# Optimization experiments

Hardware: AMD Instinct MI355X
Metric: run time of the kernel (lower is better)

Reference implementation:

```python
"""Interleaved hybrid decoder trunk: 4 pre-RMSNorm residual layers cycling three causal token mixers.

Layer i uses token mixer (i mod 3) and is followed by a SwiGLU FFN:
  0: short gated convolution (LFM2-style)  y = W_out(B * conv3(C * h)), with [B|C|h] = x W_in
  1: Griffin recurrent block: GeLU gate branch * RG-LRU(conv4(x W_x)), associative scan over positions
  2: multi-head latent attention (DeepSeek-V3 style) with QK-norm and a shared decoupled rotary key
  3: short gated convolution (own parameters)
Inputs:  x (BATCH, SEQ, D_MODEL) float32, positions (BATCH, SEQ) int32, plus parameters
         stacked per mixer type (leading dim = number of layers using that mixer) or per layer.
Output:  residual stream (BATCH, SEQ, D_MODEL).
"""
import math
import jax, jax.numpy as jnp
from jax import lax

D_MODEL = 1024
BATCH = 8
SEQ = 4096
DEPTH = 4

N_MIXERS = 3
N_CONV_LAYERS = (DEPTH + 2) // 3
N_LRU_LAYERS = (DEPTH + 1) // 3
N_MLA_LAYERS = DEPTH // 3

CONV_WIDTH = 3

LRU_WIDTH = 1280
LRU_BLOCKS = 10
LRU_BLOCK_W = LRU_WIDTH // LRU_BLOCKS
LRU_CONV_WIDTH = 4
LRU_C = 8.0

MLA_HEADS = 8
Q_LORA_RANK = 384
KV_LORA_RANK = 256
QK_NOPE_DIM = 128
QK_ROPE_DIM = 64
V_HEAD_DIM = 128
ROPE_THETA = 10000.0
Q_BLOCK = 128

D_FF = ((8 * D_MODEL // 3 + 255) // 256) * 256

NORM_EPS = 1e-6


def rms_norm(x, g):
    xf = x.astype(jnp.float32)
    y = xf * lax.rsqrt(jnp.mean(xf * xf, axis=-1, keepdims=True) + NORM_EPS)
    return (y * g.astype(jnp.float32)).astype(x.dtype)


def causal_depthwise_conv(x, w):
    width, ch = w.shape
    return lax.conv_general_dilated(
        x, w[:, None, :].astype(x.dtype), window_strides=(1,),
        padding=[(width - 1, 0)], dimension_numbers=('NWC', 'WIO', 'NWC'),
        feature_group_count=ch)


def short_conv_mixer(xn, w_in, w_conv, w_out):
    b_gate, c_gate, h = jnp.split(xn @ w_in, 3, axis=-1)
    y = b_gate * causal_depthwise_conv(c_gate * h, w_conv)
    return y @ w_out


def rg_lru(xs, wa, ba, wx, bx, lam):
    bsz, seq, width = xs.shape
    xb = xs.reshape(bsz, seq, LRU_BLOCKS, LRU_BLOCK_W)
    r = jax.nn.sigmoid(jnp.einsum('bsnd,nde->bsne', xb, wa) + ba).reshape(bsz, seq, width)
    i = jax.nn.sigmoid(jnp.einsum('bsnd,nde->bsne', xb, wx) + bx).reshape(bsz, seq, width)
    log_a = LRU_C * r.astype(jnp.float32) * jax.nn.log_sigmoid(lam.astype(jnp.float32))
    a = jnp.exp(log_a)
    mult = jnp.sqrt(-jnp.expm1(2.0 * log_a))
    b = mult * (i * xs).astype(jnp.float32)

    def combine(left, right):
        a_l, b_l = left
        a_r, b_r = right
        return a_l * a_r, a_r * b_l + b_r

    _, h = lax.associative_scan(combine, (a, b), axis=1)
    return h.astype(xs.dtype)


def recurrent_mixer(xn, w_in, conv_w, conv_b, gate_a_w, gate_a_b, gate_x_w, gate_x_b, lam, w_out):
    gate_branch, rec_branch = jnp.split(xn @ w_in, 2, axis=-1)
    gate = jax.nn.gelu(gate_branch, approximate=True)
    rec = causal_depthwise_conv(rec_branch, conv_w) + conv_b
    h = rg_lru(rec, gate_a_w, gate_a_b, gate_x_w, gate_x_b, lam)
    return (gate * h) @ w_out


def apply_rope(t, cos, sin):
    half = t.shape[-1] // 2
    tf = t.astype(jnp.float32)
    t1, t2 = tf[..., :half], tf[..., half:]
    return jnp.concatenate([t1 * cos - t2 * sin, t2 * cos + t1 * sin], axis=-1).astype(t.dtype)


def mla_mixer(xn, cos, sin, w_down, q_norm, kv_norm, w_uq, w_ukv,
              qn_norm, qr_norm, kn_norm, kr_norm, w_o):
    bsz, seq, _ = xn.shape
    c = xn @ w_down
    c_q = c[..., :Q_LORA_RANK]
    c_kv = c[..., Q_LORA_RANK:Q_LORA_RANK + KV_LORA_RANK]
    k_rope = c[..., Q_LORA_RANK + KV_LORA_RANK:]

    q = (rms_norm(c_q, q_norm) @ w_uq).reshape(bsz, seq, MLA_HEADS, QK_NOPE_DIM + QK_ROPE_DIM)
    kv = (rms_norm(c_kv, kv_norm) @ w_ukv).reshape(bsz, seq, MLA_HEADS, QK_NOPE_DIM + V_HEAD_DIM)
    q_nope = rms_norm(q[..., :QK_NOPE_DIM], qn_norm)
    q_rope = apply_rope(rms_norm(q[..., QK_NOPE_DIM:], qr_norm), cos[:, :, None, :], sin[:, :, None, :])
    k_nope = rms_norm(kv[..., :QK_NOPE_DIM], kn_norm)
    v = kv[..., QK_NOPE_DIM:]
    k_rope = apply_rope(rms_norm(k_rope, kr_norm), cos, sin)

    scale = 1.0 / math.sqrt(QK_NOPE_DIM + QK_ROPE_DIM)
    n_blk = seq // Q_BLOCK

    def to_blocks(t):
        return t.reshape(bsz, n_blk, Q_BLOCK, *t.shape[2:]).transpose(1, 0, 2, 3, 4)

    k_idx = jnp.arange(seq)

    def attend(args):
        qn_b, qr_b, start = args
        s = (jnp.einsum('bqhd,bkhd->bhqk', qn_b, k_nope)
             + jnp.einsum('bqhr,bkr->bhqk', qr_b, k_rope)).astype(jnp.float32) * scale
        q_idx = start + jnp.arange(Q_BLOCK)
        mask = k_idx[None, :] <= q_idx[:, None]
        s = jnp.where(mask, s, jnp.finfo(jnp.float32).min)
        p = jax.nn.softmax(s, axis=-1).astype(v.dtype)
        return jnp.einsum('bhqk,bkhd->bqhd', p, v)

    starts = jnp.arange(n_blk, dtype=jnp.int32) * Q_BLOCK
    o = lax.map(attend, (to_blocks(q_nope), to_blocks(q_rope), starts))
    o = o.transpose(1, 0, 2, 3, 4).reshape(bsz, seq, MLA_HEADS * V_HEAD_DIM)
    return o @ w_o


def swiglu_ffn(xn, w_gu, w_down):
    gate, up = jnp.split(xn @ w_gu, 2, axis=-1)
    return (jax.nn.silu(gate) * up) @ w_down


def setup_inputs(seed: int = 0) -> dict:
    key = jax.random.key(seed)
    ks = iter(jax.random.split(key, 40))
    f32 = jnp.float32
    res = (2 * DEPTH) ** -0.5

    def nrm(shape, scale):
        return jax.random.normal(next(ks), shape, f32) * scale

    def gain(shape):
        return 1.0 + 0.05 * jax.random.normal(next(ks), shape, f32)

    x = jax.random.normal(next(ks), (BATCH, SEQ, D_MODEL), f32)
    offset = jax.random.randint(next(ks), (BATCH, 1), 0, 1024, dtype=jnp.int32)
    positions = offset + jnp.arange(SEQ, dtype=jnp.int32)[None, :]

    mix_norm = gain((DEPTH, D_MODEL))

    nA = N_CONV_LAYERS
    conv_w_in = nrm((nA, D_MODEL, 3 * D_MODEL), D_MODEL ** -0.5)
    conv_w = nrm((nA, CONV_WIDTH, D_MODEL), CONV_WIDTH ** -0.5)
    conv_w_out = nrm((nA, D_MODEL, D_MODEL), D_MODEL ** -0.5 * res)

    nB = N_LRU_LAYERS
    lru_w_in = nrm((nB, D_MODEL, 2 * LRU_WIDTH), D_MODEL ** -0.5)
    lru_conv_w = nrm((nB, LRU_CONV_WIDTH, LRU_WIDTH), LRU_CONV_WIDTH ** -0.5)
    lru_conv_b = nrm((nB, LRU_WIDTH), 0.01)
    lru_gate_a_w = nrm((nB, LRU_BLOCKS, LRU_BLOCK_W, LRU_BLOCK_W), LRU_BLOCK_W ** -0.5)
    lru_gate_a_b = nrm((nB, LRU_BLOCKS, LRU_BLOCK_W), 0.01)
    lru_gate_x_w = nrm((nB, LRU_BLOCKS, LRU_BLOCK_W, LRU_BLOCK_W), LRU_BLOCK_W ** -0.5)
    lru_gate_x_b = nrm((nB, LRU_BLOCKS, LRU_BLOCK_W), 0.01)
    a0 = jax.random.uniform(next(ks), (nB, LRU_WIDTH), f32, 0.9, 0.999)
    lru_lambda = jnp.log(a0) - jnp.log1p(-a0)
    lru_w_out = nrm((nB, LRU_WIDTH, D_MODEL), LRU_WIDTH ** -0.5 * res)

    nC = N_MLA_LAYERS
    mla_w_down = nrm((nC, D_MODEL, Q_LORA_RANK + KV_LORA_RANK + QK_ROPE_DIM), D_MODEL ** -0.5)
    mla_q_norm = gain((nC, Q_LORA_RANK))
    mla_kv_norm = gain((nC, KV_LORA_RANK))
    mla_w_uq = nrm((nC, Q_LORA_RANK, MLA_HEADS * (QK_NOPE_DIM + QK_ROPE_DIM)), Q_LORA_RANK ** -0.5)
    mla_w_ukv = nrm((nC, KV_LORA_RANK, MLA_HEADS * (QK_NOPE_DIM + V_HEAD_DIM)), KV_LORA_RANK ** -0.5)
    mla_qn_norm = gain((nC, QK_NOPE_DIM))
    mla_qr_norm = gain((nC, QK_ROPE_DIM))
    mla_kn_norm = gain((nC, QK_NOPE_DIM))
    mla_kr_norm = gain((nC, QK_ROPE_DIM))
    mla_w_o = nrm((nC, MLA_HEADS * V_HEAD_DIM, D_MODEL), (MLA_HEADS * V_HEAD_DIM) ** -0.5 * res)

    ffn_norm = gain((DEPTH, D_MODEL))
    ffn_w_gu = nrm((DEPTH, D_MODEL, 2 * D_FF), D_MODEL ** -0.5)
    ffn_w_down = nrm((DEPTH, D_FF, D_MODEL), D_FF ** -0.5 * res)

    return {'x': x, 'positions': positions, 'mix_norm': mix_norm,
            'conv_w_in': conv_w_in, 'conv_w': conv_w, 'conv_w_out': conv_w_out,
            'lru_w_in': lru_w_in, 'lru_conv_w': lru_conv_w, 'lru_conv_b': lru_conv_b,
            'lru_gate_a_w': lru_gate_a_w, 'lru_gate_a_b': lru_gate_a_b,
            'lru_gate_x_w': lru_gate_x_w, 'lru_gate_x_b': lru_gate_x_b,
            'lru_lambda': lru_lambda, 'lru_w_out': lru_w_out,
            'mla_w_down': mla_w_down, 'mla_q_norm': mla_q_norm, 'mla_kv_norm': mla_kv_norm,
            'mla_w_uq': mla_w_uq, 'mla_w_ukv': mla_w_ukv,
            'mla_qn_norm': mla_qn_norm, 'mla_qr_norm': mla_qr_norm,
            'mla_kn_norm': mla_kn_norm, 'mla_kr_norm': mla_kr_norm, 'mla_w_o': mla_w_o,
            'ffn_norm': ffn_norm, 'ffn_w_gu': ffn_w_gu, 'ffn_w_down': ffn_w_down}


def reference(x, positions, mix_norm, conv_w_in, conv_w, conv_w_out,
              lru_w_in, lru_conv_w, lru_conv_b, lru_gate_a_w, lru_gate_a_b,
              lru_gate_x_w, lru_gate_x_b, lru_lambda, lru_w_out,
              mla_w_down, mla_q_norm, mla_kv_norm, mla_w_uq, mla_w_ukv,
              mla_qn_norm, mla_qr_norm, mla_kn_norm, mla_kr_norm, mla_w_o,
              ffn_norm, ffn_w_gu, ffn_w_down):
    inv_freq = ROPE_THETA ** (-jnp.arange(0, QK_ROPE_DIM, 2, dtype=jnp.float32) / QK_ROPE_DIM)
    angle = positions.astype(jnp.float32)[..., None] * inv_freq
    cos, sin = jnp.cos(angle), jnp.sin(angle)

    h = x
    for i in range(DEPTH):
        kind, j = i % N_MIXERS, i // N_MIXERS
        xn = rms_norm(h, mix_norm[i])
        if kind == 0:
            y = short_conv_mixer(xn, conv_w_in[j], conv_w[j], conv_w_out[j])
        elif kind == 1:
            y = recurrent_mixer(xn, lru_w_in[j], lru_conv_w[j], lru_conv_b[j],
                                lru_gate_a_w[j], lru_gate_a_b[j], lru_gate_x_w[j],
                                lru_gate_x_b[j], lru_lambda[j], lru_w_out[j])
        else:
            y = mla_mixer(xn, cos, sin, mla_w_down[j], mla_q_norm[j], mla_kv_norm[j],
                          mla_w_uq[j], mla_w_ukv[j], mla_qn_norm[j], mla_qr_norm[j],
                          mla_kn_norm[j], mla_kr_norm[j], mla_w_o[j])
        h = h + y
        h = h + swiglu_ffn(rms_norm(h, ffn_norm[i]), ffn_w_gu[i], ffn_w_down[i])
    return h
```

## Files before the change

### kernel.hip

```cpp
#include <hip/hip_runtime.h>
#include <hip/hip_cooperative_groups.h>
#include <cstdio>
namespace cg = cooperative_groups;

#define LAS __attribute__((address_space(3)))
typedef unsigned short bf16_t;
typedef short bf16x8 __attribute__((ext_vector_type(8)));
typedef short s16x4 __attribute__((ext_vector_type(4)));
typedef float f32x2 __attribute__((ext_vector_type(2)));
typedef float f32x4 __attribute__((ext_vector_type(4)));
typedef float f32x16 __attribute__((ext_vector_type(16)));
typedef unsigned u32x2 __attribute__((ext_vector_type(2)));
typedef unsigned u32x4 __attribute__((ext_vector_type(4)));
typedef __bf16 bf2_t __attribute__((ext_vector_type(2)));

constexpr int T = 32768, DM = 1024, SEQ = 4096, NBATCH = 8, DFF = 2816, LW = 1280;
constexpr int NTHREADS = 512;
constexpr float EPS = 1e-6f;
constexpr size_t MiB = 1ull << 20;
constexpr size_t OFF_WCIN = 0;
constexpr size_t OFF_WCOUT = 12 * MiB;
constexpr size_t OFF_WLIN = 16 * MiB;
constexpr size_t OFF_WLG = 21 * MiB;
constexpr size_t OFF_WLOUT = 22 * MiB + MiB / 4;
constexpr size_t OFF_WMD = 24 * MiB + 3 * MiB / 4;
constexpr size_t OFF_WUQ = 26 * MiB + MiB / 4;
constexpr size_t OFF_WUKV = 27 * MiB + 3 * MiB / 8;
constexpr size_t OFF_WO = 28 * MiB + 3 * MiB / 8;
constexpr size_t OFF_WGU = 31 * MiB;
constexpr size_t OFF_WDN = 75 * MiB;
constexpr size_t OFF_HB = 97 * MiB;
constexpr size_t OFF_SSQ = 161 * MiB;
constexpr size_t OFF_CL = OFF_SSQ + 11ull * T * 4;
constexpr size_t OFF_R = 163 * MiB;
constexpr size_t OFF_ACT = OFF_R;
constexpr size_t OFF_U = OFF_R, OFF_BG = OFF_R + 64 * MiB, OFF_Y = OFF_R + 128 * MiB;
constexpr size_t OFF_GATE = OFF_R, OFF_RECB = OFF_R + 80 * MiB, OFF_XS = OFF_R + 160 * MiB, OFF_LA = OFF_R + 240 * MiB, OFF_CARRY = OFF_R + 320 * MiB;
constexpr size_t OFF_CBUF = OFF_R, OFF_OBUF = OFF_R, OFF_QB = OFF_R + 64 * MiB, OFF_KVB = OFF_R + 160 * MiB, OFF_KR = OFF_R + 288 * MiB;
constexpr size_t WS_NEED = OFF_R + 326 * MiB;

struct Params { const void* in[28]; float* out; unsigned char* ws; };
typedef const void* kptr_t;
typedef const __attribute__((address_space(4))) kptr_t* KA;
#define P_IN(i) (ka[(i)])
#define P_OUT ((float*)ka[28])
#define P_WS ((unsigned char*)ka[29])

__device__ __forceinline__ unsigned pk_bf16(float lo, float hi) { bf2_t v = __builtin_convertvector((f32x2){lo, hi}, bf2_t); return __builtin_bit_cast(unsigned, v); }
__device__ __forceinline__ float bf_lo(unsigned w) { return __uint_as_float(w << 16); }
__device__ __forceinline__ float bf_hi(unsigned w) { return __uint_as_float(w & 0xffff0000u); }
__device__ __forceinline__ float bf1(bf16_t b) { return __uint_as_float(((unsigned)b) << 16); }
__device__ __forceinline__ float wave_sum(float v) {
#pragma unroll
    for (int o = 32; o >= 1; o >>= 1) v += __shfl_xor(v, o);
    return v;
}
__device__ __forceinline__ int otid() { int t = threadIdx.x; asm volatile("" : "+v"(t)); return t; }
__device__ __forceinline__ int obid() { int t = blockIdx.x; asm volatile("" : "+s"(t)); return t; }
__device__ __forceinline__ int ogrid() { int t = gridDim.x; asm volatile("" : "+s"(t)); return t; }
__device__ __forceinline__ float fast_sigmoid(float x) { return __builtin_amdgcn_rcpf(1.0f + __expf(-x)); }

namespace pg8 {
constexpr int BM = 256, BK = 64, HALF = 128, HTB = HALF * BK * 2, STAGE_BYTES = 8 * HTB, NXCD = 8, WGM = 8;
__device__ __forceinline__ int lds_byte(int r, int c) { const int st = (r >> 4) * 2 + (c >> 5), rr = r & 15, cc = c & 31, ob = rr * 64 + cc * 2; return st * 1024 + (ob ^ (((ob >> 9) & 1) << 5)); }
__device__ __forceinline__ void stage_rc(int b, int& R, int& C) { const int st = b / 1024, sb = b % 1024, swz = sb ^ (((sb >> 9) & 1) << 5); R = (st >> 1) * 16 + swz / 64; C = (st & 1) * 32 + (swz % 64) / 2; }
__device__ __forceinline__ int perm32(int rho) { const int n = rho >> 4, i = rho & 15; return 8 * (i >> 2) + 4 * n + (i & 3); }
// ... 78 lines not shown
            PG8_BAR; PG8_WAIT_L(0); PG8_MMA(1, 0, At, B0); PG8_BAR; PG8_SCHED;
            PG8_STAGE(PG8_SB(1, 1), b3 + hstepB, voffB);
            PG8_WAIT_V(6); PG8_BAR; PG8_MMA(1, 1, At, B1); PG8_BAR;
        }
        E(acc, cur, wr, wc, fr, fq);
        if (!has_next) break;
#pragma unroll
        for (int a = 0; a < 2; ++a)
#pragma unroll
            for (int b = 0; b < 2; ++b)
#pragma unroll
                for (int m = 0; m < 4; ++m)
#pragma unroll
                    for (int n = 0; n < 2; ++n) acc[a][b][m][n] = (f32x4){0.f, 0.f, 0.f, 0.f};
        cur = nxt; cA = nA; cB = nB; ++ui;
    }
    PG8_WAIT_V(0);
    if (wr == 0) PG8_BAR;
    PG8_BAR;
#undef PG8_SA
#undef PG8_SB
#undef PG8_STAGE
#undef PG8_LDA
#undef PG8_LDB
#undef PG8_MMA
#undef PG8_WAIT_V
#undef PG8_WAIT_L
#undef PG8_BAR
#undef PG8_SCHED
}
}

struct EP {
    bf16_t* o0; bf16_t* o1; int ld0, ld1, split, mode, type;
    const float* rs; float inv_dim;
    float* ssq0; float* ssq1;
    const float* resid; float* fout;
    const bf16_t* xs; const float* ba; const float* bx; const float* cl;
};
__device__ __forceinline__ void load_rstd(const EP& p, int row0, float (&rstd)[2][4]) {
#pragma unroll
    for (int ai = 0; ai < 2; ++ai)
#pragma unroll
        for (int m = 0; m < 4; ++m) rstd[ai][m] = p.rs ? rsqrtf(p.rs[row0 + ai * 128 + m * 16] * p.inv_dim + EPS) : 1.0f;
}
__device__ __forceinline__ u32x4 pack8(const f32x4 a, const f32x4 b) { u32x4 w; w.x = pk_bf16(a[0], a[1]); w.y = pk_bf16(a[2], a[3]); w.z = pk_bf16(b[0], b[1]); w.w = pk_bf16(b[2], b[3]); return w; }

struct EpiAll {
    static constexpr bool PERM = true;
    EP p;
    __device__ __forceinline__ void operator()(const f32x4 (&acc)[2][2][4][2], const pg8::Unit& u, int wr, int wc, int fr, int fq) const {
        const int row0 = u.pm * 256 + wr * 64 + fr;
        if (p.type == 0) {
            float rstd[2][4]; load_rstd(p, row0, rstd);
            if (u.pn < p.split) {
                const int col = u.pn * 128 + wc * 32 + fq * 8;
#pragma unroll
                for (int ai = 0; ai < 2; ++ai)
#pragma unroll
                    for (int m = 0; m < 4; ++m) {
                        const float r = rstd[ai][m];
                        f32x4 v[2];
#pragma unroll
                        for (int n = 0; n < 2; ++n) {
                            const f32x4 g = acc[ai][0][m][n] * r, uu = acc[ai][1][m][n] * r;
                            if (p.mode == 0) {
#pragma unroll
                                for (int j = 0; j < 4; ++j) v[n][j] = g[j] * fast_sigmoid(g[j]) * uu[j];
                            } else v[n] = g * uu;
                        }
                        *(u32x4*)(p.o0 + (size_t)(row0 + ai * 128 + m * 16) * p.ld0 + col) = pack8(v[0], v[1]);
                    }
            } else {
                const int col = (u.pn - p.split) * 256 + wc * 32 + fq * 8;
#pragma unroll
                for (int ai = 0; ai < 2; ++ai)
#pragma unroll
// ... 3 lines not shown
                        for (int bj = 0; bj < 2; ++bj)
                            *(u32x4*)(p.o1 + (size_t)(row0 + ai * 128 + m * 16) * p.ld1 + col + bj * 128) = pack8(acc[ai][bj][m][0] * r, acc[ai][bj][m][1] * r);
                    }
            }
        } else if (p.type == 1) {
            float rstd[2][4]; load_rstd(p, row0, rstd);
            const bool second = u.pn >= p.split;
            bf16_t* ob = second ? p.o1 : p.o0; const int ld = second ? p.ld1 : p.ld0;
            const int col = (second ? u.pn - p.split : u.pn) * 256 + wc * 32 + fq * 8;
            const bool gelu = (p.mode == 1) && !second;
#pragma unroll
            for (int ai = 0; ai < 2; ++ai)
#pragma unroll
                for (int m = 0; m < 4; ++m) {
                    const float r = rstd[ai][m]; const int row = row0 + ai * 128 + m * 16;
                    float sq[2];
#pragma unroll
                    for (int bj = 0; bj < 2; ++bj) {
                        f32x4 v0 = acc[ai][bj][m][0] * r, v1 = acc[ai][bj][m][1] * r;
                        if (gelu) {
#pragma unroll
                            for (int j = 0; j < 4; ++j) {
                                const float a = v0[j], b = v1[j];
                                v0[j] = a * fast_sigmoid(1.5957691216f * (a + 0.044715f * a * a * a));
                                v1[j] = b * fast_sigmoid(1.5957691216f * (b + 0.044715f * b * b * b));
                            }
                        }
                        sq[bj] = (v0[0] * v0[0] + v0[1] * v0[1]) + (v0[2] * v0[2] + v0[3] * v0[3]) + (v1[0] * v1[0] + v1[1] * v1[1]) + (v1[2] * v1[2] + v1[3] * v1[3]);
                        *(u32x4*)(ob + (size_t)row * ld + col + bj * 128) = pack8(v0, v1);
                    }
                    if (p.mode == 2) {
                        float s = (u.pn == 2) ? sq[0] : sq[0] + sq[1];
                        s += __shfl_xor(s, 16); s += __shfl_xor(s, 32);
                        if (fq == 0) atomicAdd((u.pn == 0 ? p.ssq0 : p.ssq1) + row, s);
                    }
                }
        } else if (p.type == 2) {
            const int col0 = u.pn * 256 + wc * 32 + 8 * fq;
#pragma unroll
            for (int ai = 0; ai < 2; ++ai)
#pragma unroll
                for (int m = 0; m < 4; ++m) {
                    const int row = row0 + ai * 128 + m * 16; const size_t off = (size_t)row * DM + col0;
                    float s = 0.f;
#pragma unroll
                    for (int bj = 0; bj < 2; ++bj) {
                        const f32x4 b0 = *(const f32x4*)(p.resid + off + bj * 128), b1 = *(const f32x4*)(p.resid + off + bj * 128 + 4);
                        const f32x4 o0 = b0 + acc[ai][bj][m][0], o1 = b1 + acc[ai][bj][m][1];
                        *(f32x4*)(p.fout + off + bj * 128) = o0; *(f32x4*)(p.fout + off + bj * 128 + 4) = o1;
                        *(u32x4*)(p.o0 + off + bj * 128) = pack8(o0, o1);
                        s += (o0[0] * o0[0] + o0[1] * o0[1]) + (o0[2] * o0[2] + o0[3] * o0[3]) + (o1[0] * o1[0] + o1[1] * o1[1]) + (o1[2] * o1[2] + o1[3] * o1[3]);
                    }
                    s += __shfl_xor(s, 16); s += __shfl_xor(s, 32);
                    if (fq == 0) atomicAdd(p.ssq0 + row, s);
                    asm volatile("" ::: "memory");
                }
        } else {
            const int col = u.pn * 128 + wc * 32 + fq * 8;
#pragma unroll
            for (int n = 0; n < 2; ++n) {
                const f32x4 ba = *(const f32x4*)(p.ba + col + 4 * n), bx = *(const f32x4*)(p.bx + col + 4 * n), cl = *(const f32x4*)(p.cl + col + 4 * n);
#pragma unroll
                for (int ai = 0; ai < 2; ++ai)
#pragma unroll
                    for (int m = 0; m < 4; ++m) {
                        const size_t off = (size_t)(row0 + ai * 128 + m * 16) * LW + col + 4 * n;
                        const u32x2 xw = *(const u32x2*)(p.xs + off);
                        const float xv[4] = {bf_lo(xw.x), bf_hi(xw.x), bf_lo(xw.y), bf_hi(xw.y)};
                        f32x4 la, bb;
#pragma unroll
                        for (int j = 0; j < 4; ++j) {
                            const float r = fast_sigmoid(acc[ai][0][m][n][j] + ba[j]), ig = fast_sigmoid(acc[ai][1][m][n][j] + bx[j]);
                            const float l = r * cl[j];
                            const float a2 = __builtin_amdgcn_exp2f(2.0f * l);
                            la[j] = l; bb[j] = sqrtf(fmaxf(1.0f - a2, 0.f)) * ig * xv[j];
                        }
                        u32x2 w0, w1; w0.x = pk_bf16(la[0], la[1]); w0.y = pk_bf16(la[2], la[3]); w1.x = pk_bf16(bb[0], bb[1]); w1.y = pk_bf16(bb[2], bb[3]);
                        *(u32x2*)(p.o0 + off) = w0;
                        *(u32x2*)(p.o1 + off) = w1;
                    }
            }
        }
    }
};

struct Job { const float* src; int K, ldsrc; bf16_t* dst; int ndst; const float* gain; int perm; };
__device__ __forceinline__ int src_col(int perm, int n0, int nsrc) {
    const int tile = n0 >> 8, r = n0 & 255;
    if (perm == 1) return r < 128 ? 128 * tile + r : DFF + 128 * tile + (r - 128);
    if (perm == 2) return tile < 8 ? (r < 128 ? 1024 + 128 * tile + r : 2048 + 128 * tile + (r - 128)) : (tile - 8) * 256 + r;
    if (perm == 3) return n0 < 256 ? 384 + n0 : (n0 < 640 ? n0 - 256 : (n0 == 640 ? 640 : -1));
    return n0 < nsrc ? n0 : -1;
}
__device__ __forceinline__ void get_job(KA ka, int j, Job& jb) {
    unsigned char* const ws = P_WS;
    const float* mixn = (const float*)P_IN(2); const float* ffnn = (const float*)P_IN(25);
        if (j < 2) { jb = Job{(const float*)P_IN(3) + (size_t)j * DM * 3072, DM, 3072, (bf16_t*)(ws + OFF_WCIN) + (size_t)j * 3072 * DM, 3072, mixn + (j == 0 ? 0 : 3) * DM, 2}; }
    else if (j < 4) { const int i = j - 2; jb = Job{(const float*)P_IN(5) + (size_t)i * DM * DM, DM, DM, (bf16_t*)(ws + OFF_WCOUT) + (size_t)i * DM * DM, DM, nullptr, 0}; }
    else if (j == 4) jb = Job{(const float*)P_IN(6), DM, 2 * LW, (bf16_t*)(ws + OFF_WLIN), 2 * LW, mixn + 1 * DM, 0};
    else if (j == 5) jb = Job{(const float*)P_IN(14), LW, DM, (bf16_t*)(ws + OFF_WLOUT), DM, nullptr, 0};
    else if (j == 6) jb = Job{(const float*)P_IN(15), DM, 704, (bf16_t*)(ws + OFF_WMD), 768, mixn + 2 * DM, 3};
    else if (j == 7) jb = Job{(const float*)P_IN(18), 384, 1536, (bf16_t*)(ws + OFF_WUQ), 1536, (const float*)P_IN(16), 0};
    else if (j == 8) jb = Job{(const float*)P_IN(19), 256, 2048, (bf16_t*)(ws + OFF_WUKV), 2048, (const float*)P_IN(17), 0};
    else if (j == 9) jb = Job{(const float*)P_IN(24), DM, DM, (bf16_t*)(ws + OFF_WO), DM, nullptr, 0};
    else if (j < 14) { const int i = j - 10; jb = Job{(const float*)P_IN(26) + (size_t)i * DM * 2 * DFF, DM, 2 * DFF, (bf16_t*)(ws + OFF_WGU) + (size_t)i * 2 * DFF * DM, 2 * DFF, ffnn + i * DM, 1}; }
    else { const int i = j - 14; jb = Job{(const float*)P_IN(27) + (size_t)i * DFF * DM, DFF, DM, (bf16_t*)(ws + OFF_WDN) + (size_t)i * DM * DFF, DM, nullptr, 0}; }
}
__device__ void phase0(KA ka, LAS unsigned char* lds) {
    unsigned char* const ws = P_WS;
    const int tid = otid(), G = ogrid(), bx = obid(), lane = tid & 63, wid = tid >> 6;
    { float* z = (float*)(ws + OFF_SSQ) + T; const int n = 10 * T; for (int i = bx * NTHREADS + tid; i < n; i += G * NTHREADS) z[i] = 0.f; }
    if (bx == 0) { const float* lam = (const float*)P_IN(13); float* cl = (float*)(ws + OFF_CL); for (int c = tid; c < LW; c += NTHREADS) cl[c] = -8.0f * 1.4426950408889634f * log1pf(expf(-lam[c])); }
    { bf16_t* wlg = (bf16_t*)(ws + OFF_WLG); const float* wa = (const float*)P_IN(9); const float* wx = (const float*)P_IN(11);
      for (int i = bx * NTHREADS + tid; i < 2560 * 256; i += G * NTHREADS) { const int k = i & 255, row = i >> 8, n = row >> 8, gsel = (row >> 7) & 1, e = row & 127;
          float v = 0.f; if ((k >> 7) == (n & 1)) v = (gsel ? wx : wa)[((size_t)n * 128 + (k & 127)) * 128 + e];
          wlg[i] = (bf16_t)(pk_bf16(v, 0.f) & 0xffffu); } }
    { const float* x = (const float*)P_IN(0); bf16_t* hb = (bf16_t*)(ws + OFF_HB); float* ssq = (float*)(ws + OFF_SSQ);
      for (int row = bx * 8 + wid; row < T; row += G * 8) { float s = 0.f;
#pragma unroll
          for (int i = 0; i < 4; ++i) { const f32x4 v = *(const f32x4*)(x + (size_t)row * DM + i * 256 + lane * 4); s += (v[0] * v[0] + v[1] * v[1]) + (v[2] * v[2] + v[3] * v[3]);
              u32x2 w; w.x = pk_bf16(v[0], v[1]); w.y = pk_bf16(v[2], v[3]); *(u32x2*)(hb + (size_t)row * DM + i * 256 + lane * 4) = w; }
          s = wave_sum(s); if (lane == 0) ssq[row] = s; } }
    LAS float* tile = (LAS float*)lds;
    for (int j = 0; j < 18; ++j) {
        Job jb; get_job(ka, j, jb);
        const int tk = jb.K / 64, tn = jb.ndst / 64, ntile = tk * tn;
        for (int t = bx; t < ntile; t += G) {
            const int k0 = (t % tk) * 64, n0 = (t / tk) * 64; const int sc = src_col(jb.perm, n0, jb.ldsrc);
            __syncthreads();
#pragma unroll
            for (int i = 0; i < 8; ++i) { const int k = i * 8 + (tid >> 6), n = tid & 63; tile[k * 65 + n] = sc >= 0 ? jb.src[(size_t)(k0 + k) * jb.ldsrc + sc + n] : 0.f; }
            __syncthreads();
            const int n = tid >> 3, kc = (tid & 7) * 8; float v[8];
#pragma unroll
            for (int i = 0; i < 8; ++i) v[i] = tile[(kc + i) * 65 + n] * (jb.gain ? jb.gain[k0 + kc + i] : 1.0f);
            u32x4 w; w.x = pk_bf16(v[0], v[1]); w.y = pk_bf16(v[2], v[3]); w.z = pk_bf16(v[4], v[5]); w.w = pk_bf16(v[6], v[7]);
            *(u32x4*)(jb.dst + (size_t)(n0 + n) * jb.K + k0 + kc) = w;
        }
    }
    __syncthreads();
}

__device__ void conv3_phase(KA ka, const float* cw) {
    unsigned char* const ws = P_WS;
// ... 254 lines not shown
#pragma unroll
                    for (int gg = 0; gg < 4; ++gg) {
                        if (gg < 3) ATT_LDV(vf[(gg + 1) & 1], gg + 1);
                        __builtin_amdgcn_sched_barrier(0);
#pragma unroll
                        for (int i = 0; i < 4; ++i) oacc[i] = __builtin_amdgcn_mfma_f32_32x32x16_bf16(vf[gg & 1][i], pb[gg >> 1][gg & 1], oacc[i], 0, 0, 0);
                        __builtin_amdgcn_sched_barrier(0);
                    }
#undef ATT_LDV
                }
                if (more) ATT_WRITEV(buf ^ 1);
                __syncthreads();
            }
#undef ATT_LOADK
#undef ATT_LOADV
#undef ATT_WRITEK
#undef ATT_WRITEV
            const float ltot = lrun + __shfl_xor(lrun, 32), inv = 1.0f / ltot;
            char* obase = (char*)(OB + ((size_t)b * SEQ + q0) * DM + h * 128);
            asm volatile("" : "+s"(obase));
            const unsigned ooff = (unsigned)(c * 2048 + hi * 8);
#pragma unroll
            for (int i = 0; i < 4; ++i)
#pragma unroll
                for (int g = 0; g < 4; ++g) {
                    u32x2 wv; wv.x = pk_bf16(oacc[i][4 * g] * inv, oacc[i][4 * g + 1] * inv); wv.y = pk_bf16(oacc[i][4 * g + 2] * inv, oacc[i][4 * g + 3] * inv);
                    *(u32x2*)(obase + ooff + 64 * i + 16 * g) = wv;
                }
        }
    }
    __syncthreads();
}

enum { OP_CIN, OP_CONV3, OP_COUT, OP_GU, OP_DOWN, OP_LIN, OP_CONV4, OP_GATE, OP_SCAN1, OP_SCAN2, OP_LOUT, OP_MDOWN, OP_UQ, OP_UKV, OP_PREP, OP_ATTN, OP_WO };
enum { GT_NONE, GT_PAIR, GT_STORE, GT_RESID, GT_GATE };
__device__ const unsigned char g_prog[26][3] = {
    {OP_CIN, 0, 1}, {OP_CONV3, 0, 1}, {OP_COUT, 0, 1}, {OP_GU, 0, 1}, {OP_DOWN, 0, 1},
    {OP_LIN, 1, 1}, {OP_CONV4, 1, 1}, {OP_GATE, 1, 1}, {OP_SCAN1, 1, 1}, {OP_SCAN2, 1, 1}, {OP_LOUT, 1, 1}, {OP_GU, 1, 1}, {OP_DOWN, 1, 1},
    {OP_MDOWN, 2, 1}, {OP_UQ, 2, 0}, {OP_UKV, 2, 1}, {OP_PREP, 2, 1}, {OP_ATTN, 2, 1}, {OP_WO, 2, 1}, {OP_GU, 2, 1}, {OP_DOWN, 2, 1},
    {OP_CIN, 3, 1}, {OP_CONV3, 3, 1}, {OP_COUT, 3, 1}, {OP_GU, 3, 1}, {OP_DOWN, 3, 1}};

__global__ void __launch_bounds__(NTHREADS) mega_fwd(Params p) {
    extern __shared__ __attribute__((aligned(16))) unsigned char lds_raw[];
    LAS unsigned char* lds = (LAS unsigned char*)lds_raw;
    cg::grid_group grid = cg::this_grid();
    KA ka = (KA)__builtin_amdgcn_kernarg_segment_ptr();
    (void)p;
    phase0(ka, lds);
    grid.sync();
    for (int st = 0; st < 26; ++st) {
        asm volatile("" : "+s"(ka));
        unsigned char* const ws = P_WS;
        float* const ssq = (float*)(ws + OFF_SSQ);
        bf16_t* const hb = (bf16_t*)(ws + OFF_HB);
        const int op = g_prog[st][0], L = g_prog[st][1], sync_after = g_prog[st][2];
        const int j = L / 3;
        int gt = GT_NONE; pg8::Gemm g{}; EP e{};
        const float* resid_in = (L == 0) ? (const float*)P_IN(0) : (const float*)P_OUT;
        switch (op) {
        case OP_CIN:
            gt = GT_PAIR; g = pg8::Gemm{hb, (const bf16_t*)(ws + OFF_WCIN) + (size_t)j * 3072 * DM, T, 3072, DM, DM, 0};
            e.o0 = (bf16_t*)(ws + OFF_U); e.ld0 = DM; e.o1 = (bf16_t*)(ws + OFF_BG); e.ld1 = DM; e.split = 8; e.mode = 1; e.rs = ssq + (size_t)(2 * L) * T; e.inv_dim = 1.0f / DM; break;
        case OP_CONV3: conv3_phase(ka, (const float*)P_IN(4) + (size_t)j * 3 * DM); break;
        case OP_COUT:
            gt = GT_RESID; g = pg8::Gemm{(const bf16_t*)(ws + OFF_Y), (const bf16_t*)(ws + OFF_WCOUT) + (size_t)j * DM * DM, T, DM, DM, DM, 0};
            e.resid = resid_in; e.fout = P_OUT; e.o0 = hb; e.ssq0 = ssq + (size_t)(2 * L + 1) * T; break;
        case OP_GU:
            gt = GT_PAIR; g = pg8::Gemm{hb, (const bf16_t*)(ws + OFF_WGU) + (size_t)L * 2 * DFF * DM, T, 2 * DFF, DM, DM, 0};
            e.o0 = (bf16_t*)(ws + OFF_ACT); e.ld0 = DFF; e.split = 1 << 20; e.mode = 0; e.rs = ssq + (size_t)(2 * L + 1) * T; e.inv_dim = 1.0f / DM; break;
        case OP_DOWN:
            gt = GT_RESID; g = pg8::Gemm{(const bf16_t*)(ws + OFF_ACT), (const bf16_t*)(ws + OFF_WDN) + (size_t)L * DM * DFF, T, DM, DFF, DFF, 0};
            e.resid = P_OUT; e.fout = P_OUT; e.o0 = hb; e.ssq0 = ssq + (size_t)(L < 3 ? 2 * L + 2 : 10) * T; break;
        case OP_LIN:
            gt = GT_STORE; g = pg8::Gemm{hb, (const bf16_t*)(ws + OFF_WLIN), T, 2 * LW, DM, DM, 0};
            e.o0 = (bf16_t*)(ws + OFF_GATE); e.ld0 = LW; e.o1 = (bf16_t*)(ws + OFF_RECB); e.ld1 = LW; e.split = 5; e.mode = 1; e.rs = ssq + (size_t)(2 * L) * T; e.inv_dim = 1.0f / DM; break;
        case OP_CONV4: conv4_phase(ka); break;
        case OP_GATE:
            gt = GT_GATE; g = pg8::Gemm{(const bf16_t*)(ws + OFF_XS), (const bf16_t*)(ws + OFF_WLG), T, 2 * LW, 256, LW, 256};
            e.o0 = (bf16_t*)(ws + OFF_LA); e.o1 = (bf16_t*)(ws + OFF_RECB); e.xs = (const bf16_t*)(ws + OFF_XS);
            e.ba = (const float*)P_IN(10); e.bx = (const float*)P_IN(12); e.cl = (const float*)(ws + OFF_CL); break;
        case OP_SCAN1: scan1_phase(ka); break;
        case OP_SCAN2: scan2_phase(ka); break;
        case OP_LOUT:
            gt = GT_RESID; g = pg8::Gemm{(const bf16_t*)(ws + OFF_GATE), (const bf16_t*)(ws + OFF_WLOUT), T, DM, LW, LW, 0};
            e.resid = resid_in; e.fout = P_OUT; e.o0 = hb; e.ssq0 = ssq + (size_t)(2 * L + 1) * T; break;
        case OP_MDOWN:
            gt = GT_STORE; g = pg8::Gemm{hb, (const bf16_t*)(ws + OFF_WMD), T, 768, DM, DM, 0};
            e.o0 = (bf16_t*)(ws + OFF_CBUF); e.ld0 = 768; e.split = 1 << 20; e.mode = 2; e.rs = ssq + (size_t)(2 * L) * T; e.inv_dim = 1.0f / DM;
            e.ssq0 = ssq + (size_t)8 * T; e.ssq1 = ssq + (size_t)9 * T; break;
        case OP_UQ:
            gt = GT_STORE; g = pg8::Gemm{(const bf16_t*)(ws + OFF_CBUF) + 256, (const bf16_t*)(ws + OFF_WUQ), T, 1536, 384, 768, 0};
            e.o0 = (bf16_t*)(ws + OFF_QB); e.ld0 = 1536; e.split = 1 << 20; e.mode = 0; e.rs = ssq + (size_t)9 * T; e.inv_dim = 1.0f / 384.0f; break;
        case OP_UKV:
            gt = GT_STORE; g = pg8::Gemm{(const bf16_t*)(ws + OFF_CBUF), (const bf16_t*)(ws + OFF_WUKV), T, 2048, 256, 768, 0};
            e.o0 = (bf16_t*)(ws + OFF_KVB); e.ld0 = 2048; e.split = 1 << 20; e.mode = 0; e.rs = ssq + (size_t)8 * T; e.inv_dim = 1.0f / 256.0f; break;
        case OP_PREP: prep_phase(ka); break;
        case OP_ATTN: attn_phase(ka, lds); break;
        case OP_WO:
            gt = GT_RESID; g = pg8::Gemm{(const bf16_t*)(ws + OFF_OBUF), (const bf16_t*)(ws + OFF_WO), T, DM, DM, DM, 0};
            e.resid = resid_in; e.fout = P_OUT; e.o0 = hb; e.ssq0 = ssq + (size_t)(2 * L + 1) * T; break;
        default: break;
        }
        if (gt != GT_NONE) {
            pg8::StaticOrder S; S.init(g.M, g.N, ogrid(), obid());
            e.type = gt - 1;
            EpiAll E{e}; pg8::gemm_phase<EpiAll>(lds, g, S, E);
        }
        if (sync_after) grid.sync();
    }
}

constexpr int LDS_BYTES = pg8::STAGE_BYTES;

extern "C" void kernel_launch(void* const* d_in, const int* in_sizes, int n_in, void* d_out, int out_size, void* d_ws, size_t ws_size, hipStream_t stream) {
    static int grid_blocks = 0;
    if (grid_blocks == 0) {
        if (n_in != 28 || ws_size < WS_NEED) { fprintf(stderr, "kernel_launch: unexpected inputs (n_in %d, ws %zu, need %zu)\n", n_in, ws_size, (size_t)WS_NEED); grid_blocks = -1; return; }
        int dev = 0, cus = 0, per_cu = 0;
        hipGetDevice(&dev);
        hipDeviceGetAttribute(&cus, hipDeviceAttributeMultiprocessorCount, dev);
        hipFuncSetAttribute((const void*)mega_fwd, hipFuncAttributeMaxDynamicSharedMemorySize, LDS_BYTES);
        hipOccupancyMaxActiveBlocksPerMultiprocessor(&per_cu, (const void*)mega_fwd, NTHREADS, LDS_BYTES);
        if (per_cu < 1) { fprintf(stderr, "kernel_launch: occupancy query returned %d\n", per_cu); per_cu = 1; }
        grid_blocks = cus;
        (void)hipGetLastError();
    }
    if (grid_blocks < 0) return;
    Params p{};
    for (int i = 0; i < 28; ++i) p.in[i] = d_in[i];
    p.out = (float*)d_out; p.ws = (unsigned char*)d_ws;
    void* args[] = {&p};
    hipError_t e = hipLaunchCooperativeKernel((const void*)mega_fwd, dim3(grid_blocks), dim3(NTHREADS), args, LDS_BYTES, stream);
    if (e != hipSuccess) fprintf(stderr, "cooperative launch failed: %s (grid %d)\n", hipGetErrorString(e), grid_blocks);
}
```

Before: 5.366 ms.

## Replace cooperative grid.sync with hierarchical per-XCD atomic barrier

Swaps the cooperative-groups grid barrier between phases for a custom two-level barrier: blocks first arrive on a per-XCD counter, then one leader per XCD arrives on a top-level counter and releases its local group through a generation word. The goal is to cut cross-die atomic traffic and barrier latency across the 26 phase syncs. It also packs the epilogue parameter struct into shared pointer slots to reduce kernarg and register pressure, and adds probe macros (off by default) for repeating ops. The cost is a hand-written barrier with spin timeouts that relies on correct XCC-id reads and memory fences.

```diff
diff --git a/kernel.hip b/kernel.hip
--- a/kernel.hip
+++ b/kernel.hip
@@ -14,6 +14,9 @@
 typedef unsigned u32x4 __attribute__((ext_vector_type(4)));
 typedef __bf16 bf2_t __attribute__((ext_vector_type(2)));
 
+#define PROBE_OP (-1)
+#define PROBE_SYNCS 0
+#define PROBE_P0 0
 constexpr int T = 32768, DM = 1024, SEQ = 4096, NBATCH = 8, DFF = 2816, LW = 1280;
 constexpr int NTHREADS = 512;
 constexpr float EPS = 1e-6f;
@@ -32,6 +35,7 @@
 constexpr size_t OFF_HB = 97 * MiB;
 constexpr size_t OFF_SSQ = 161 * MiB;
 constexpr size_t OFF_CL = OFF_SSQ + 11ull * T * 4;
+constexpr size_t OFF_BAR = OFF_CL + 8192;
 constexpr size_t OFF_R = 163 * MiB;
 constexpr size_t OFF_ACT = OFF_R;
 constexpr size_t OFF_U = OFF_R, OFF_BG = OFF_R + 64 * MiB, OFF_Y = OFF_R + 128 * MiB;
@@ -176,17 +180,23 @@
 }
 
 struct EP {
-    bf16_t* o0; bf16_t* o1; int ld0, ld1, split, mode, type;
-    const float* rs; float inv_dim;
-    float* ssq0; float* ssq1;
-    const float* resid; float* fout;
-    const bf16_t* xs; const float* ba; const float* bx; const float* cl;
+    bf16_t* o0; bf16_t* o1; const void* q2; void* q3; void* q4; const void* q5;
+    int ld0, ld1, split, mode, type; float inv_dim;
 };
+#define EP_RS(p) ((const float*)(p).q2)
+#define EP_SSQ0(p) ((float*)(p).q3)
+#define EP_SSQ1(p) ((float*)(p).q4)
+#define EP_RESID(p) ((const float*)(p).q2)
+#define EP_FOUT(p) ((float*)(p).q4)
+#define EP_XS(p) ((const bf16_t*)(p).q2)
+#define EP_BA(p) ((const float*)(p).q3)
+#define EP_BX(p) ((const float*)(p).q4)
+#define EP_CL(p) ((const float*)(p).q5)
 __device__ __forceinline__ void load_rstd(const EP& p, int row0, float (&rstd)[2][4]) {
 #pragma unroll
     for (int ai = 0; ai < 2; ++ai)
 #pragma unroll
-        for (int m = 0; m < 4; ++m) rstd[ai][m] = p.rs ? rsqrtf(p.rs[row0 + ai * 128 + m * 16] * p.inv_dim + EPS) : 1.0f;
+        for (int m = 0; m < 4; ++m) rstd[ai][m] = rsqrtf(EP_RS(p)[row0 + ai * 128 + m * 16] * p.inv_dim + EPS);
 }
 __device__ __forceinline__ u32x4 pack8(const f32x4 a, const f32x4 b) { u32x4 w; w.x = pk_bf16(a[0], a[1]); w.y = pk_bf16(a[2], a[3]); w.z = pk_bf16(b[0], b[1]); w.w = pk_bf16(b[2], b[3]); return w; }
 
@@ -256,7 +266,7 @@
                     if (p.mode == 2) {
                         float s = (u.pn == 2) ? sq[0] : sq[0] + sq[1];
                         s += __shfl_xor(s, 16); s += __shfl_xor(s, 32);
-                        if (fq == 0) atomicAdd((u.pn == 0 ? p.ssq0 : p.ssq1) + row, s);
+                        if (fq == 0) atomicAdd((u.pn == 0 ? EP_SSQ0(p) : EP_SSQ1(p)) + row, s);
                     }
                 }
         } else if (p.type == 2) {
@@ -269,27 +279,27 @@
                     float s = 0.f;
 #pragma unroll
                     for (int bj = 0; bj < 2; ++bj) {
-                        const f32x4 b0 = *(const f32x4*)(p.resid + off + bj * 128), b1 = *(const f32x4*)(p.resid + off + bj * 128 + 4);
+                        const f32x4 b0 = *(const f32x4*)(EP_RESID(p) + off + bj * 128), b1 = *(const f32x4*)(EP_RESID(p) + off + bj * 128 + 4);
                         const f32x4 o0 = b0 + acc[ai][bj][m][0], o1 = b1 + acc[ai][bj][m][1];
-                        *(f32x4*)(p.fout + off + bj * 128) = o0; *(f32x4*)(p.fout + off + bj * 128 + 4) = o1;
+                        *(f32x4*)(EP_FOUT(p) + off + bj * 128) = o0; *(f32x4*)(EP_FOUT(p) + off + bj * 128 + 4) = o1;
                         *(u32x4*)(p.o0 + off + bj * 128) = pack8(o0, o1);
                         s += (o0[0] * o0[0] + o0[1] * o0[1]) + (o0[2] * o0[2] + o0[3] * o0[3]) + (o1[0] * o1[0] + o1[1] * o1[1]) + (o1[2] * o1[2] + o1[3] * o1[3]);
                     }
                     s += __shfl_xor(s, 16); s += __shfl_xor(s, 32);
-                    if (fq == 0) atomicAdd(p.ssq0 + row, s);
+                    if (fq == 0) atomicAdd(EP_SSQ0(p) + row, s);
                     asm volatile("" ::: "memory");
                 }
         } else {
             const int col = u.pn * 128 + wc * 32 + fq * 8;
 #pragma unroll
             for (int n = 0; n < 2; ++n) {
-                const f32x4 ba = *(const f32x4*)(p.ba + col + 4 * n), bx = *(const f32x4*)(p.bx + col + 4 * n), cl = *(const f32x4*)(p.cl + col + 4 * n);
+                const f32x4 ba = *(const f32x4*)(EP_BA(p) + col + 4 * n), bx = *(const f32x4*)(EP_BX(p) + col + 4 * n), cl = *(const f32x4*)(EP_CL(p) + col + 4 * n);
 #pragma unroll
                 for (int ai = 0; ai < 2; ++ai)
 #pragma unroll
                     for (int m = 0; m < 4; ++m) {
                         const size_t off = (size_t)(row0 + ai * 128 + m * 16) * LW + col + 4 * n;
-                        const u32x2 xw = *(const u32x2*)(p.xs + off);
+                        const u32x2 xw = *(const u32x2*)(EP_XS(p) + off);
                         const float xv[4] = {bf_lo(xw.x), bf_hi(xw.x), bf_lo(xw.y), bf_hi(xw.y)};
                         f32x4 la, bb;
 #pragma unroll
@@ -334,6 +344,7 @@
     unsigned char* const ws = P_WS;
     const int tid = otid(), G = ogrid(), bx = obid(), lane = tid & 63, wid = tid >> 6;
     { float* z = (float*)(ws + OFF_SSQ) + T; const int n = 10 * T; for (int i = bx * NTHREADS + tid; i < n; i += G * NTHREADS) z[i] = 0.f; }
+    if (bx == 0) { unsigned* bw = (unsigned*)(ws + OFF_BAR); for (int i = tid; i < 3456; i += NTHREADS) bw[i] = 0u; }
     if (bx == 0) { const float* lam = (const float*)P_IN(13); float* cl = (float*)(ws + OFF_CL); for (int c = tid; c < LW; c += NTHREADS) cl[c] = -8.0f * 1.4426950408889634f * log1pf(expf(-lam[c])); }
     { bf16_t* wlg = (bf16_t*)(ws + OFF_WLG); const float* wa = (const float*)P_IN(9); const float* wx = (const float*)P_IN(11);
       for (int i = bx * NTHREADS + tid; i < 2560 * 256; i += G * NTHREADS) { const int k = i & 255, row = i >> 8, n = row >> 8, gsel = (row >> 7) & 1, e = row & 127;
@@ -654,6 +665,67 @@
     __syncthreads();
 }
 
+#define XB_TMO      128
+#define XB_XCNT(j)  (256  + 64 * (j))
+#define XB_XSUB(j)  (1280 + 64 * (j))
+#define XB_XGEN(j)  (2304 + 64 * (j))
+#define XB_TOP      3328
+#define XB_TOPGEN   3392
+#define XCD_BAR_WORDS 3456
+#define XB_SPIN_CAP (1u << 20)
+__device__ __forceinline__ unsigned xb_ld(unsigned* p)              { return __hip_atomic_load(p, __ATOMIC_RELAXED, __HIP_MEMORY_SCOPE_AGENT); }
+__device__ __forceinline__ unsigned xb_add(unsigned* p, unsigned v) { return __hip_atomic_fetch_add(p, v, __ATOMIC_RELAXED, __HIP_MEMORY_SCOPE_AGENT); }
+__device__ __forceinline__ unsigned xb_xcc_id() { return (unsigned)__builtin_amdgcn_s_getreg((3 << 11) | 20) & 0xFu; }
+#define XB_SPIN(cond, bar) do { unsigned _sp = 0; while (cond) { __builtin_amdgcn_s_sleep(1); \
+    if ((++_sp & 255u) == 0u) { if (xb_ld(&(bar)[XB_TMO])) break; if (_sp > XB_SPIN_CAP) { atomicAdd(&(bar)[XB_TMO], 1u); break; } } } } while (0)
+struct XcdBarrier { unsigned* bar; unsigned x; volatile LAS unsigned* st; };
+__device__ __forceinline__ XcdBarrier xcd_barrier_post(unsigned* bar, volatile LAS unsigned* st) {
+    XcdBarrier b; b.bar = bar; b.x = xb_xcc_id(); b.st = st;
+    if (threadIdx.x == 0) (void)xb_add(&bar[XB_XCNT(b.x)], 1u);
+    return b;
+}
+__device__ __forceinline__ void xcd_barrier_complete(unsigned* bar, unsigned x, unsigned& nloc, unsigned& nx) {
+    const unsigned G = gridDim.x * gridDim.y * gridDim.z;
+    unsigned sum, cnt, mine, sp = 0u;
+    for (;;) {
+        sum = 0u; cnt = 0u; mine = 0u;
+#pragma unroll
+        for (unsigned j = 0; j < 16; ++j) { const unsigned c = xb_ld(&bar[XB_XCNT(j)]); sum += c; cnt += (c > 0u) ? 1u : 0u; mine = (j == x) ? c : mine; }
+        if (sum == G) break;
+        __builtin_amdgcn_s_sleep(1);
+        if ((++sp & 255u) == 0u) { if (xb_ld(&bar[XB_TMO])) break; if (sp > XB_SPIN_CAP) { atomicAdd(&bar[XB_TMO], 1u); break; } }
+    }
+    nloc = mine > 0u ? mine : 1u; nx = cnt > 0u ? cnt : 1u;
+}
+__device__ __forceinline__ void xcd_barrier(const XcdBarrier& b) {
+    asm volatile("s_waitcnt vmcnt(0)" ::: "memory");
+    __syncthreads();
+    if (threadIdx.x == 0) {
+        unsigned* bar = b.bar;
+        __builtin_amdgcn_s_waitcnt(0);
+        unsigned nloc = b.st[0], nx = b.st[1];
+        if (nloc == 0u) { xcd_barrier_complete(bar, b.x, nloc, nx); b.st[0] = nloc; b.st[1] = nx; }
+        const unsigned old = xb_add(&bar[XB_XSUB(b.x)], 1u);
+        const unsigned gen = old / nloc;
+        if (old + 1u == (gen + 1u) * nloc) {
+            __builtin_amdgcn_fence(__ATOMIC_RELEASE, "agent");
+            asm volatile("s_waitcnt vmcnt(0)" ::: "memory");
+            const unsigned og = xb_add(&bar[XB_TOP], 1u);
+            const unsigned tg = og / nx;
+            if (og + 1u == (tg + 1u) * nx) xb_add(&bar[XB_TOPGEN], 1u);
+            else XB_SPIN(xb_ld(&bar[XB_TOPGEN]) == tg, bar);
+            __builtin_amdgcn_fence(__ATOMIC_ACQUIRE, "agent");
+            xb_add(&bar[XB_XGEN(b.x)], 1u);
+            asm volatile("s_waitcnt vmcnt(0)" ::: "memory");
+        } else {
+            XB_SPIN(xb_ld(&bar[XB_XGEN(b.x)]) == gen, bar);
+            __builtin_amdgcn_fence(__ATOMIC_ACQUIRE, "agent");
+            asm volatile("s_waitcnt vmcnt(0)" ::: "memory");
+        }
+    }
+    __syncthreads();
+}
+
 enum { OP_CIN, OP_CONV3, OP_COUT, OP_GU, OP_DOWN, OP_LIN, OP_CONV4, OP_GATE, OP_SCAN1, OP_SCAN2, OP_LOUT, OP_MDOWN, OP_UQ, OP_UKV, OP_PREP, OP_ATTN, OP_WO };
 enum { GT_NONE, GT_PAIR, GT_STORE, GT_RESID, GT_GATE };
 __device__ const unsigned char g_prog[26][3] = {
@@ -668,9 +740,16 @@
     cg::grid_group grid = cg::this_grid();
     KA ka = (KA)__builtin_amdgcn_kernarg_segment_ptr();
     (void)p;
+    volatile LAS unsigned* xst = (volatile LAS unsigned*)(lds + pg8::STAGE_BYTES);
+    if (threadIdx.x < 4) xst[threadIdx.x] = 0u;
+    __syncthreads();
+    for (int i = 0; i < PROBE_P0; ++i) { phase0(ka, lds); grid.sync(); }
     phase0(ka, lds);
     grid.sync();
-    for (int st = 0; st < 26; ++st) {
+    (void)xcd_barrier_post((unsigned*)(P_WS + OFF_BAR), xst);
+#define GRID_BAR() do { XcdBarrier xb_; xb_.bar = (unsigned*)(P_WS + OFF_BAR); xb_.x = xb_xcc_id(); xb_.st = (volatile LAS unsigned*)(lds + pg8::STAGE_BYTES); xcd_barrier(xb_); } while (0)
+    for (int i = 0; i < PROBE_SYNCS; ++i) GRID_BAR();
+    for (int st = 0, rep = 0; st < 26; ++st) {
         asm volatile("" : "+s"(ka));
         unsigned char* const ws = P_WS;
         float* const ssq = (float*)(ws + OFF_SSQ);
@@ -682,45 +761,45 @@
         switch (op) {
         case OP_CIN:
             gt = GT_PAIR; g = pg8::Gemm{hb, (const bf16_t*)(ws + OFF_WCIN) + (size_t)j * 3072 * DM, T, 3072, DM, DM, 0};
-            e.o0 = (bf16_t*)(ws + OFF_U); e.ld0 = DM; e.o1 = (bf16_t*)(ws + OFF_BG); e.ld1 = DM; e.split = 8; e.mode = 1; e.rs = ssq + (size_t)(2 * L) * T; e.inv_dim = 1.0f / DM; break;
+            e.o0 = (bf16_t*)(ws + OFF_U); e.ld0 = DM; e.o1 = (bf16_t*)(ws + OFF_BG); e.ld1 = DM; e.split = 8; e.mode = 1; e.q2 = ssq + (size_t)(2 * L) * T; e.inv_dim = 1.0f / DM; break;
         case OP_CONV3: conv3_phase(ka, (const float*)P_IN(4) + (size_t)j * 3 * DM); break;
         case OP_COUT:
             gt = GT_RESID; g = pg8::Gemm{(const bf16_t*)(ws + OFF_Y), (const bf16_t*)(ws + OFF_WCOUT) + (size_t)j * DM * DM, T, DM, DM, DM, 0};
-            e.resid = resid_in; e.fout = P_OUT; e.o0 = hb; e.ssq0 = ssq + (size_t)(2 * L + 1) * T; break;
+            e.q2 = resid_in; e.q4 = P_OUT; e.o0 = hb; e.q3 = ssq + (size_t)(2 * L + 1) * T; break;
         case OP_GU:
             gt = GT_PAIR; g = pg8::Gemm{hb, (const bf16_t*)(ws + OFF_WGU) + (size_t)L * 2 * DFF * DM, T, 2 * DFF, DM, DM, 0};
-            e.o0 = (bf16_t*)(ws + OFF_ACT); e.ld0 = DFF; e.split = 1 << 20; e.mode = 0; e.rs = ssq + (size_t)(2 * L + 1) * T; e.inv_dim = 1.0f / DM; break;
+            e.o0 = (bf16_t*)(ws + OFF_ACT); e.ld0 = DFF; e.split = 1 << 20; e.mode = 0; e.q2 = ssq + (size_t)(2 * L + 1) * T; e.inv_dim = 1.0f / DM; break;
         case OP_DOWN:
             gt = GT_RESID; g = pg8::Gemm{(const bf16_t*)(ws + OFF_ACT), (const bf16_t*)(ws + OFF_WDN) + (size_t)L * DM * DFF, T, DM, DFF, DFF, 0};
-            e.resid = P_OUT; e.fout = P_OUT; e.o0 = hb; e.ssq0 = ssq + (size_t)(L < 3 ? 2 * L + 2 : 10) * T; break;
+            e.q2 = P_OUT; e.q4 = P_OUT; e.o0 = hb; e.q3 = ssq + (size_t)(L < 3 ? 2 * L + 2 : 10) * T; break;
         case OP_LIN:
             gt = GT_STORE; g = pg8::Gemm{hb, (const bf16_t*)(ws + OFF_WLIN), T, 2 * LW, DM, DM, 0};
-            e.o0 = (bf16_t*)(ws + OFF_GATE); e.ld0 = LW; e.o1 = (bf16_t*)(ws + OFF_RECB); e.ld1 = LW; e.split = 5; e.mode = 1; e.rs = ssq + (size_t)(2 * L) * T; e.inv_dim = 1.0f / DM; break;
+            e.o0 = (bf16_t*)(ws + OFF_GATE); e.ld0 = LW; e.o1 = (bf16_t*)(ws + OFF_RECB); e.ld1 = LW; e.split = 5; e.mode = 1; e.q2 = ssq + (size_t)(2 * L) * T; e.inv_dim = 1.0f / DM; break;
         case OP_CONV4: conv4_phase(ka); break;
         case OP_GATE:
             gt = GT_GATE; g = pg8::Gemm{(const bf16_t*)(ws + OFF_XS), (const bf16_t*)(ws + OFF_WLG), T, 2 * LW, 256, LW, 256};
-            e.o0 = (bf16_t*)(ws + OFF_LA); e.o1 = (bf16_t*)(ws + OFF_RECB); e.xs = (const bf16_t*)(ws + OFF_XS);
-            e.ba = (const float*)P_IN(10); e.bx = (const float*)P_IN(12); e.cl = (const float*)(ws + OFF_CL); break;
+            e.o0 = (bf16_t*)(ws + OFF_LA); e.o1 = (bf16_t*)(ws + OFF_RECB); e.q2 = (const bf16_t*)(ws + OFF_XS);
+            e.q3 = (void*)P_IN(10); e.q4 = (void*)P_IN(12); e.q5 = (const float*)(ws + OFF_CL); break;
         case OP_SCAN1: scan1_phase(ka); break;
         case OP_SCAN2: scan2_phase(ka); break;
         case OP_LOUT:
             gt = GT_RESID; g = pg8::Gemm{(const bf16_t*)(ws + OFF_GATE), (const bf16_t*)(ws + OFF_WLOUT), T, DM, LW, LW, 0};
-            e.resid = resid_in; e.fout = P_OUT; e.o0 = hb; e.ssq0 = ssq + (size_t)(2 * L + 1) * T; break;
+            e.q2 = resid_in; e.q4 = P_OUT; e.o0 = hb; e.q3 = ssq + (size_t)(2 * L + 1) * T; break;
         case OP_MDOWN:
             gt = GT_STORE; g = pg8::Gemm{hb, (const bf16_t*)(ws + OFF_WMD), T, 768, DM, DM, 0};
-            e.o0 = (bf16_t*)(ws + OFF_CBUF); e.ld0 = 768; e.split = 1 << 20; e.mode = 2; e.rs = ssq + (size_t)(2 * L) * T; e.inv_dim = 1.0f / DM;
-            e.ssq0 = ssq + (size_t)8 * T; e.ssq1 = ssq + (size_t)9 * T; break;
+            e.o0 = (bf16_t*)(ws + OFF_CBUF); e.ld0 = 768; e.split = 1 << 20; e.mode = 2; e.q2 = ssq + (size_t)(2 * L) * T; e.inv_dim = 1.0f / DM;
+            e.q3 = ssq + (size_t)8 * T; e.q4 = ssq + (size_t)9 * T; break;
         case OP_UQ:
             gt = GT_STORE; g = pg8::Gemm{(const bf16_t*)(ws + OFF_CBUF) + 256, (const bf16_t*)(ws + OFF_WUQ), T, 1536, 384, 768, 0};
-            e.o0 = (bf16_t*)(ws + OFF_QB); e.ld0 = 1536; e.split = 1 << 20; e.mode = 0; e.rs = ssq + (size_t)9 * T; e.inv_dim = 1.0f / 384.0f; break;
+            e.o0 = (bf16_t*)(ws + OFF_QB); e.ld0 = 1536; e.split = 1 << 20; e.mode = 0; e.q2 = ssq + (size_t)9 * T; e.inv_dim = 1.0f / 384.0f; break;
         case OP_UKV:
             gt = GT_STORE; g = pg8::Gemm{(const bf16_t*)(ws + OFF_CBUF), (const bf16_t*)(ws + OFF_WUKV), T, 2048, 256, 768, 0};
-            e.o0 = (bf16_t*)(ws + OFF_KVB); e.ld0 = 2048; e.split = 1 << 20; e.mode = 0; e.rs = ssq + (size_t)8 * T; e.inv_dim = 1.0f / 256.0f; break;
+            e.o0 = (bf16_t*)(ws + OFF_KVB); e.ld0 = 2048; e.split = 1 << 20; e.mode = 0; e.q2 = ssq + (size_t)8 * T; e.inv_dim = 1.0f / 256.0f; break;
         case OP_PREP: prep_phase(ka); break;
         case OP_ATTN: attn_phase(ka, lds); break;
         case OP_WO:
             gt = GT_RESID; g = pg8::Gemm{(const bf16_t*)(ws + OFF_OBUF), (const bf16_t*)(ws + OFF_WO), T, DM, DM, DM, 0};
-            e.resid = resid_in; e.fout = P_OUT; e.o0 = hb; e.ssq0 = ssq + (size_t)(2 * L + 1) * T; break;
+            e.q2 = resid_in; e.q4 = P_OUT; e.o0 = hb; e.q3 = ssq + (size_t)(2 * L + 1) * T; break;
         default: break;
         }
         if (gt != GT_NONE) {
@@ -728,11 +807,12 @@
             e.type = gt - 1;
             EpiAll E{e}; pg8::gemm_phase<EpiAll>(lds, g, S, E);
         }
-        if (sync_after) grid.sync();
-    }
-}
-
-constexpr int LDS_BYTES = pg8::STAGE_BYTES;
+        if (sync_after) GRID_BAR();
+        if (PROBE_OP >= 0 && op == PROBE_OP && rep == 0) { if (!sync_after) GRID_BAR(); rep = 1; --st; } else rep = 0;
+    }
+}
+
+constexpr int LDS_BYTES = pg8::STAGE_BYTES + 64;
 
 extern "C" void kernel_launch(void* const* d_in, const int* in_sizes, int n_in, void* d_out, int out_size, void* d_ws, size_t ws_size, hipStream_t stream) {
     static int grid_blocks = 0;
```

Result: faster. 4.880 ms (-9.1%).
